# Kernel tuning notes

Measured on AMD Instinct MI355X. Metric: run time of the kernel, lower is better.

The kernel has to match this reference:

```python
import jax, jax.numpy as jnp
from jax import lax
import numpy as np

D_MODEL = 1024
BATCH = 32
SEQ = 2048
DEPTH = 1
DEC_BATCH = 4
DEC_SEQ = 8192

F32 = jnp.float32
RMS_EPS = 1e-6
N_MEM = 256
MLA_HEADS = 8
MLA_NOPE = 64
MLA_ROPE = 32
MLA_QK = MLA_NOPE + MLA_ROPE
MLA_V = 64
Q_LORA = 384
KV_LORA = 256
ROPE_THETA = 10000.0
Q_BLOCK = 128
RW_HEADS = 8
RW_HEAD = 64
RW_DIM = RW_HEADS * RW_HEAD
DECAY_LORA = 64
AAA_LORA = 64
GATE_LORA = 128
RW_COLS = 3 * RW_DIM + 2 * DECAY_LORA + 2 * AAA_LORA + GATE_LORA
LNX_EPS = 64e-5
X_HEADS = 4
X_HEAD = 128
X_DIM = X_HEADS * X_HEAD
N_BRANCH = 3
MLA_COLS = Q_LORA + KV_LORA + MLA_ROPE
IN_COLS = MLA_COLS + RW_COLS + X_DIM + N_BRANCH * D_MODEL
D_FF = 2816


def rms_norm(x, g, eps=RMS_EPS):
    xf = x.astype(F32)
    y = xf * lax.rsqrt(jnp.mean(xf * xf, axis=-1, keepdims=True) + eps)
    return (y * g.astype(F32)).astype(x.dtype)


def shift_prev(x):
    return jnp.pad(x, ((0, 0), (1, 0), (0, 0)))[:, :-1]


def shift_next(x):
    return jnp.pad(x, ((0, 0), (0, 1), (0, 0)))[:, 1:]


def rope(x, T):
    half = MLA_ROPE // 2
    inv = jnp.power(ROPE_THETA, -jnp.arange(half, dtype=F32) / half)
    ang = jnp.arange(T, dtype=F32)[:, None] * inv[None, :]
    cos = jnp.cos(ang)[None, :, None, :]
    sin = jnp.sin(ang)[None, :, None, :]
    x1 = x[..., :half].astype(F32)
    x2 = x[..., half:].astype(F32)
    return jnp.concatenate([x1 * cos - x2 * sin, x2 * cos + x1 * sin], axis=-1).astype(x.dtype)


def blocked_attention(q, k, v, scale):
    B, T, H, Dq = q.shape
    nb = T // Q_BLOCK
    qb = jnp.moveaxis(q.reshape(B, nb, Q_BLOCK, H, Dq), 1, 0)

    def one(qblk):
        s = jnp.einsum('bqhd,bkhd->bhqk', qblk, k).astype(F32) * scale
        p = jax.nn.softmax(s, axis=-1)
        return jnp.einsum('bhqk,bkhd->bqhd', p.astype(v.dtype), v)

    o = lax.map(one, qb)
    return jnp.moveaxis(o, 0, 1).reshape(B, T, H, v.shape[-1])


def wkv7_scan(r, decay, k, v, kk, b, reverse):
    B, T, H, N = r.shape
    xs = tuple(jnp.moveaxis(a, 1, 0) for a in (r, decay, k, v, kk, b))

    def step(S, inp):
        r_t, w_t, k_t, v_t, kk_t, b_t = inp
        sa = jnp.einsum('bhvk,bhk->bhv', S, kk_t)
        S = S * w_t[:, :, None, :] - sa[..., None] * b_t[:, :, None, :] + v_t[..., None] * k_t[:, :, None, :]
        y = jnp.einsum('bhvk,bhk->bhv', S, r_t)
        return S, y

    S0 = jnp.zeros((B, H, N, N), F32)
    _, ys = lax.scan(step, S0, xs, reverse=reverse)
    return jnp.moveaxis(ys, 0, 1)


def rwkv7_direction(r, k, v, kk, wl, al, w0, w2, a0, a2, k_a, r_k, reverse):
    B, T, _ = r.shape
    hs = lambda t: t.reshape(B, T, RW_HEADS, RW_HEAD)
    w = -jax.nn.softplus(-(w0.astype(F32) + jnp.tanh(wl) @ w2.astype(F32))) - 0.5
    decay = jnp.exp(-jnp.exp(w))
    a = jax.nn.sigmoid(a0.astype(F32) + al @ a2.astype(F32))
    kd = k * (1.0 + (a - 1.0) * k_a.astype(F32))
    rh, kdh, vh = hs(r), hs(kd), hs(v)
    y = wkv7_scan(rh, hs(decay), kdh, vh, kk, kk * hs(a), reverse)
    bonus = jnp.sum(rh * kdh * r_k.astype(F32), axis=-1, keepdims=True) * vh
    return y + bonus


def encoder_layer(x, mem, p, l):
    B, T, _ = x.shape
    h = rms_norm(x, p['norm_mix_g'][l])
    proj = h @ p['w_in'][l]
    idx = [int(i) for i in np.cumsum([Q_LORA, KV_LORA, MLA_ROPE, RW_COLS, X_DIM])]
    c_q, c_kv, k_r, rw, xq, gate_logits = jnp.split(proj, idx, axis=-1)

    H = MLA_HEADS
    q = (rms_norm(c_q, p['q_norm_g'][l]) @ p['w_uq'][l]).reshape(B, T, H, MLA_QK)
    kv = (rms_norm(c_kv, p['kv_norm_g'][l]) @ p['w_ukv'][l]).reshape(B, T, H, MLA_NOPE + MLA_V)
    k_nope, v_a = kv[..., :MLA_NOPE], kv[..., MLA_NOPE:]
    k = jnp.concatenate([k_nope, jnp.broadcast_to(k_r[:, :, None, :], (B, T, H, MLA_ROPE))], axis=-1)
    q = rms_norm(q, p['mla_qn_g'][l])
    k = rms_norm(k, p['mla_kn_g'][l])
    q = jnp.concatenate([q[..., :MLA_NOPE], rope(q[..., MLA_NOPE:], T)], axis=-1)
    k = jnp.concatenate([k[..., :MLA_NOPE], rope(k[..., MLA_NOPE:], T)], axis=-1)
    o_a = blocked_attention(q, k, v_a, MLA_QK ** -0.5).reshape(B, T, H * MLA_V) @ p['w_o_a'][l]

    rwf = rw.astype(F32)
    rwf = rwf + p['mu_prev'][l].astype(F32) * (shift_prev(rwf) - rwf) + p['mu_next'][l].astype(F32) * (shift_next(rwf) - rwf)
    idx2 = [int(i) for i in np.cumsum([RW_DIM, RW_DIM, RW_DIM, DECAY_LORA, DECAY_LORA, AAA_LORA, AAA_LORA])]
    r7, k7, v7, wl_f, wl_b, al_f, al_b, gl = jnp.split(rwf, idx2, axis=-1)
    kk = (k7 * p['k_k'][l].astype(F32)).reshape(B, T, RW_HEADS, RW_HEAD)
    kk = kk / jnp.maximum(jnp.sqrt(jnp.sum(kk * kk, axis=-1, keepdims=True)), 1e-12)
    y_f = rwkv7_direction(r7, k7, v7, kk, wl_f, al_f, p['w0_f'][l], p['w2_f'][l], p['a0_f'][l], p['a2_f'][l], p['k_a'][l], p['r_k'][l], False)
    y_b = rwkv7_direction(r7, k7, v7, kk, wl_b, al_b, p['w0_b'][l], p['w2_b'][l], p['a0_b'][l], p['a2_b'][l], p['k_a'][l], p['r_k'][l], True)
    y7 = y_f + y_b
    mu = jnp.mean(y7, axis=-1, keepdims=True)
    var = jnp.mean(jnp.square(y7 - mu), axis=-1, keepdims=True)
    y7 = ((y7 - mu) * lax.rsqrt(var + LNX_EPS)).reshape(B, T, RW_DIM)
    y7 = y7 * p['lnx_g'][l].astype(F32) + p['lnx_b'][l].astype(F32)
    g7 = jax.nn.sigmoid(gl) @ p['g2'][l].astype(F32)
    o_b = (y7 * g7).astype(x.dtype) @ p['w_o_b'][l]

    m = rms_norm(mem, p['mem_norm_g'][l])
    mkv = (m @ p['w_mkv'][l]).reshape(B, N_MEM, X_HEADS, 2 * X_HEAD)
    mk, mv = mkv[..., :X_HEAD], mkv[..., X_HEAD:]
    xqh = rms_norm(xq.reshape(B, T, X_HEADS, X_HEAD), p['x_qn_g'][l])
    mk = rms_norm(mk, p['x_kn_g'][l])
    s = jnp.einsum('bqhd,bkhd->bhqk', xqh, mk).astype(F32) * (X_HEAD ** -0.5)
    pr = jax.nn.softmax(s, axis=-1)
    o_c = jnp.einsum('bhqk,bkhd->bqhd', pr.astype(mv.dtype), mv).reshape(B, T, X_DIM) @ p['w_o_c'][l]

    gates = jax.nn.sigmoid(gate_logits.astype(F32)).reshape(B, T, N_BRANCH, D_MODEL).astype(x.dtype)
    merged = gates[:, :, 0] * o_a + gates[:, :, 1] * o_b + gates[:, :, 2] * o_c
    x = x + merged @ p['w_out'][l]

    h2 = rms_norm(x, p['norm_ffn_g'][l])
    up = h2 @ p['w_up'][l]
    u_gate, u_val = up[..., :D_FF], up[..., D_FF:]
    cw = p['conv_w'][l]
    c = cw[0] * shift_prev(u_gate) + cw[1] * u_gate + cw[2] * shift_next(u_gate) + p['conv_b'][l]
    act = jax.nn.gelu(c, approximate=False) * u_val
    return x + act @ p['w_down'][l]


def setup_inputs(seed: int = 0) -> dict:
    key = jax.random.key(seed)
    ks = iter(jax.random.split(key, 64))

    def nrm(shape, scale):
        return jax.random.normal(next(ks), shape, F32) * scale

    def gain(shape):
        return 1.0 + nrm(shape, 0.1)

    L = DEPTH
    return {
        'x_prompt': nrm((BATCH, SEQ, D_MODEL), 1.0),
        'x_sample': nrm((DEC_BATCH, DEC_SEQ, D_MODEL), 1.0),
        'mem_prompt': nrm((BATCH, N_MEM, D_MODEL), 1.0),
        'mem_sample': nrm((DEC_BATCH, N_MEM, D_MODEL), 1.0),
        'norm_mix_g': gain((L, D_MODEL)),
        'w_in': nrm((L, D_MODEL, IN_COLS), D_MODEL ** -0.5),
        'q_norm_g': gain((L, Q_LORA)),
        'w_uq': nrm((L, Q_LORA, MLA_HEADS * MLA_QK), Q_LORA ** -0.5),
        'kv_norm_g': gain((L, KV_LORA)),
        'w_ukv': nrm((L, KV_LORA, MLA_HEADS * (MLA_NOPE + MLA_V)), KV_LORA ** -0.5),
        'mla_qn_g': gain((L, MLA_QK)),
        'mla_kn_g': gain((L, MLA_QK)),
        'w_o_a': nrm((L, MLA_HEADS * MLA_V, D_MODEL), (MLA_HEADS * MLA_V) ** -0.5),
        'mu_prev': 0.3 + nrm((L, RW_COLS), 0.1),
        'mu_next': 0.3 + nrm((L, RW_COLS), 0.1),
        'w0_f': -2.0 + nrm((L, RW_DIM), 1.0),
        'w2_f': nrm((L, DECAY_LORA, RW_DIM), 0.5 * DECAY_LORA ** -0.5),
        'a0_f': nrm((L, RW_DIM), 0.1),
        'a2_f': nrm((L, AAA_LORA, RW_DIM), 0.5 * AAA_LORA ** -0.5),
        'w0_b': -2.0 + nrm((L, RW_DIM), 1.0),
        'w2_b': nrm((L, DECAY_LORA, RW_DIM), 0.5 * DECAY_LORA ** -0.5),
        'a0_b': nrm((L, RW_DIM), 0.1),
        'a2_b': nrm((L, AAA_LORA, RW_DIM), 0.5 * AAA_LORA ** -0.5),
        'g2': nrm((L, GATE_LORA, RW_DIM), GATE_LORA ** -0.5),
        'k_k': 0.85 + nrm((L, RW_DIM), 0.05),
        'k_a': 1.0 + nrm((L, RW_DIM), 0.1),
        'r_k': nrm((L, RW_HEADS, RW_HEAD), 0.1),
        'lnx_g': gain((L, RW_DIM)),
        'lnx_b': nrm((L, RW_DIM), 0.02),
        'w_o_b': nrm((L, RW_DIM, D_MODEL), RW_DIM ** -0.5),
        'mem_norm_g': gain((L, D_MODEL)),
        'w_mkv': nrm((L, D_MODEL, 2 * X_DIM), D_MODEL ** -0.5),
        'x_qn_g': gain((L, X_HEAD)),
        'x_kn_g': gain((L, X_HEAD)),
        'w_o_c': nrm((L, X_DIM, D_MODEL), X_DIM ** -0.5),
        'w_out': nrm((L, D_MODEL, D_MODEL), D_MODEL ** -0.5),
        'norm_ffn_g': gain((L, D_MODEL)),
        'w_up': nrm((L, D_MODEL, 2 * D_FF), D_MODEL ** -0.5),
        'conv_w': nrm((L, 3, D_FF), 3 ** -0.5),
        'conv_b': nrm((L, D_FF), 0.02),
        'w_down': nrm((L, D_FF, D_MODEL), D_FF ** -0.5),
    }


def reference(x_prompt, x_sample, mem_prompt, mem_sample, norm_mix_g, w_in, q_norm_g, w_uq, kv_norm_g, w_ukv,
              mla_qn_g, mla_kn_g, w_o_a, mu_prev, mu_next, w0_f, w2_f, a0_f, a2_f, w0_b, w2_b, a0_b, a2_b,
              g2, k_k, k_a, r_k, lnx_g, lnx_b, w_o_b, mem_norm_g, w_mkv, x_qn_g, x_kn_g, w_o_c, w_out,
              norm_ffn_g, w_up, conv_w, conv_b, w_down):
    p = dict(norm_mix_g=norm_mix_g, w_in=w_in, q_norm_g=q_norm_g, w_uq=w_uq, kv_norm_g=kv_norm_g, w_ukv=w_ukv,
             mla_qn_g=mla_qn_g, mla_kn_g=mla_kn_g, w_o_a=w_o_a, mu_prev=mu_prev, mu_next=mu_next,
             w0_f=w0_f, w2_f=w2_f, a0_f=a0_f, a2_f=a2_f, w0_b=w0_b, w2_b=w2_b, a0_b=a0_b, a2_b=a2_b,
             g2=g2, k_k=k_k, k_a=k_a, r_k=r_k, lnx_g=lnx_g, lnx_b=lnx_b, w_o_b=w_o_b,
             mem_norm_g=mem_norm_g, w_mkv=w_mkv, x_qn_g=x_qn_g, x_kn_g=x_kn_g, w_o_c=w_o_c, w_out=w_out,
             norm_ffn_g=norm_ffn_g, w_up=w_up, conv_w=conv_w, conv_b=conv_b, w_down=w_down)
    y_prompt = x_prompt
    y_sample = x_sample
    for l in range(DEPTH):
        y_prompt = encoder_layer(y_prompt, mem_prompt, p, l)
        y_sample = encoder_layer(y_sample, mem_sample, p, l)
    return (y_prompt, y_sample)
```

## Files before the change

kernel.hip:

```cpp
#include <hip/hip_runtime.h>
#include <hip/hip_cooperative_groups.h>
#include <cstdio>
#include <cstdint>
namespace cg = cooperative_groups;

typedef unsigned short u16;
typedef __attribute__((ext_vector_type(8))) short bf16x8;
typedef __attribute__((ext_vector_type(16))) float f32x16;

#ifndef MEGA
#define MEGA 1
#endif

constexpr int NT = 98304;
constexpr int NTP = 65536;
constexpr int NMEMROWS = 9216;
constexpr int NTHREADS = 256;
constexpr int LDS_BYTES = 73728;

constexpr size_t OFF_CTL = 0;
constexpr size_t OFF_WIN = 4096;
constexpr size_t OFF_WUQ = OFF_WIN + (size_t)6272 * 1024 * 2;
constexpr size_t OFF_WUKV = OFF_WUQ + (size_t)768 * 384 * 2;
constexpr size_t OFF_WOA = OFF_WUKV + (size_t)1024 * 256 * 2;
constexpr size_t OFF_WOB = OFF_WOA + (size_t)1024 * 768 * 2;
constexpr size_t OFF_WOC = OFF_WOB + (size_t)1024 * 512 * 2;
constexpr size_t OFF_WMKV = OFF_WOC + (size_t)1024 * 512 * 2;
constexpr size_t OFF_WOUT = OFF_WMKV + (size_t)2048 * 1024 * 2;
constexpr size_t OFF_WUP = OFF_WOUT + (size_t)1024 * 1024 * 2;
constexpr size_t OFF_WDOWN = OFF_WUP + (size_t)5632 * 1024 * 2;
constexpr size_t OFF_G2 = OFF_WDOWN + (size_t)1024 * 2816 * 2;
constexpr size_t OFF_W2F = OFF_G2 + (size_t)512 * 128 * 2;
constexpr size_t OFF_W2B = OFF_W2F + 65536;
constexpr size_t OFF_A2F = OFF_W2B + 65536;
constexpr size_t OFF_A2B = OFF_A2F + 65536;
constexpr size_t OFF_H = 50331648;
static_assert(OFF_A2B + 65536 <= OFF_H, "weights overflow");
constexpr size_t OFF_CQKV = OFF_H + (size_t)NT * 1024 * 2;
constexpr size_t OFF_RW = OFF_CQKV + (size_t)NT * 672 * 2;
constexpr size_t OFF_XQ = OFF_RW + (size_t)NT * 1920 * 2;
constexpr size_t OFF_MH = OFF_XQ + (size_t)NT * 512 * 2;
constexpr size_t OFF_MKV = OFF_MH + (size_t)NMEMROWS * 1024 * 2;
constexpr size_t OFF_MK = OFF_MKV + (size_t)NMEMROWS * 2048 * 2;
constexpr size_t OFF_MVT = OFF_MK + (size_t)NMEMROWS * 512 * 2;
constexpr size_t OFF_YB = OFF_MVT + (size_t)NMEMROWS * 512 * 2;
constexpr size_t WS_END = OFF_YB + (size_t)NT * 512 * 2;
static_assert(WS_END <= (size_t)1073741824, "workspace overflow");
constexpr size_t OFF_YF = OFF_CQKV;
constexpr size_t OFF_MERGED = OFF_RW;
constexpr size_t OFF_ACT = OFF_CQKV;
static_assert((size_t)NT * 2816 * 2 <= OFF_MH - OFF_CQKV, "act overflow");
constexpr size_t DO_Q = 0;
constexpr size_t DO_K = (size_t)NT * 768 * 2;
constexpr size_t DO_VT = DO_K + (size_t)NT * 768 * 2;

struct Params {
  const float* in[41];
  float* out;
  unsigned char* ws;
  int lo, hi;
};

typedef __bf16 bf16x2_t __attribute__((ext_vector_type(2)));
typedef float f32x2_t __attribute__((ext_vector_type(2)));
__device__ __forceinline__ unsigned pack2(float a, float b) {
  f32x2_t f = {a, b};
  bf16x2_t h = __builtin_convertvector(f, bf16x2_t);
  return __builtin_bit_cast(unsigned, h);
}
__device__ __forceinline__ u16 f2bf(float f) { return (u16)(pack2(f, f) & 0xffffu); }
__device__ __forceinline__ float bf2f(u16 b) { return __uint_as_float(((unsigned)b) << 16); }
__device__ __forceinline__ float bflo(unsigned u) { return __uint_as_float(u << 16); }
__device__ __forceinline__ float bfhi(unsigned u) { return __uint_as_float(u & 0xffff0000u); }

template <int CTRL>
__device__ __forceinline__ float dppf(float v) {
  return __int_as_float(__builtin_amdgcn_mov_dpp(__float_as_int(v), CTRL, 0xF, 0xF, true));
}
__device__ __forceinline__ float sum16(float v) {
  v += dppf<0xB1>(v);
  v += dppf<0x4E>(v);
  v += dppf<0x141>(v);
  v += dppf<0x140>(v);
  return v;
}
__device__ __forceinline__ float sum8(float v) {
  v += dppf<0xB1>(v);
  v += dppf<0x4E>(v);
  v += dppf<0x141>(v);
  return v;
}
__device__ __forceinline__ float wave_sum(float v) {
  v = sum16(v);
  v += __shfl_xor(v, 16);
  v += __shfl_xor(v, 32);
  return v;
}
__device__ __forceinline__ float sigmoidf_(float x) { return 1.f / (1.f + __expf(-x)); }

__device__ __forceinline__ void tok_seq(int g, int& seq, int& start, int& T) {
  if (g < NTP) { seq = g >> 11; start = seq << 11; T = 2048; }
  else { int s = (g - NTP) >> 13; seq = 32 + s; start = NTP + (s << 13); T = 8192; }
}
__device__ __forceinline__ size_t vt_base(int seq) {
  return seq < 32 ? (size_t)seq * (512 * 2048) : (size_t)32 * 512 * 2048 + (size_t)(seq - 32) * (512 * 8192);
}

struct Acc { f32x16 a[2][2]; };
constexpr int LROW = 72;
constexpr int LTILE = 128 * LROW;

__device__ __forceinline__ void acc_zero(Acc& acc) {
#pragma unroll
  for (int i = 0; i < 2; i++)
#pragma unroll
    for (int j = 0; j < 2; j++)
#pragma unroll
      for (int r = 0; r < 16; r++) acc.a[i][j][r] = 0.f;
}

__device__ __forceinline__ void gemm_compute(Acc& acc, const u16* lds, int b) {
  const int lane = threadIdx.x & 63, wave = threadIdx.x >> 6, wm = wave >> 1, wn = wave & 1;
  const u16* A = lds + b * (2 * LTILE) + (64 * wm + (lane & 31)) * LROW + 8 * (lane >> 5);
  const u16* B = lds + b * (2 * LTILE) + LTILE + (64 * wn + (lane & 31)) * LROW + 8 * (lane >> 5);
#pragma unroll
  for (int s = 0; s < 4; s++) {
    bf16x8 a0 = *(const bf16x8*)(A + 16 * s);
    bf16x8 a1 = *(const bf16x8*)(A + 32 * LROW + 16 * s);
    bf16x8 b0 = *(const bf16x8*)(B + 16 * s);
    bf16x8 b1 = *(const bf16x8*)(B + 32 * LROW + 16 * s);
    acc.a[0][0] = __builtin_amdgcn_mfma_f32_32x32x16_bf16(a0, b0, acc.a[0][0], 0, 0, 0);
    acc.a[0][1] = __builtin_amdgcn_mfma_f32_32x32x16_bf16(a0, b1, acc.a[0][1], 0, 0, 0);
    acc.a[1][0] = __builtin_amdgcn_mfma_f32_32x32x16_bf16(a1, b0, acc.a[1][0], 0, 0, 0);
    acc.a[1][1] = __builtin_amdgcn_mfma_f32_32x32x16_bf16(a1, b1, acc.a[1][1], 0, 0, 0);
  }
}

template <bool SINGLE = false, bool DEEP = true>
__device__ __forceinline__ void gemm_main(Acc& acc, u16* lds, const u16* pa0, const u16* pa1, const u16* pa2,
                                          const u16* pa3, const u16* pb0, const u16* pb1, const u16* pb2,
                                          const u16* pb3, int K) {
  const int tid = threadIdx.x;
  const int lr = tid >> 3, lk = (tid & 7) * 8;
  uint4 xa0, xa1, xa2, xa3, xb0, xb1, xb2, xb3;
  uint4 ya0, ya1, ya2, ya3, yb0, yb1, yb2, yb3;
  const int nk = K >> 6;
#define GLOAD(S, k0)                                                                         \
  S##a0 = *(const uint4*)(pa0 + (k0) + lk); S##a1 = *(const uint4*)(pa1 + (k0) + lk);         \
  S##a2 = *(const uint4*)(pa2 + (k0) + lk); S##a3 = *(const uint4*)(pa3 + (k0) + lk);         \
  S##b0 = *(const uint4*)(pb0 + (k0) + lk); S##b1 = *(const uint4*)(pb1 + (k0) + lk);         \
  S##b2 = *(const uint4*)(pb2 + (k0) + lk); S##b3 = *(const uint4*)(pb3 + (k0) + lk);
#define SSTORE(S, b)                                                                         \
  {                                                                                          \
    u16* A_ = lds + (b) * (2 * LTILE) + lr * LROW + lk;                                      \
    u16* B_ = A_ + LTILE;                                                                    \
    *(uint4*)(A_) = S##a0; *(uint4*)(A_ + 32 * LROW) = S##a1;                                \
    *(uint4*)(A_ + 64 * LROW) = S##a2; *(uint4*)(A_ + 96 * LROW) = S##a3;                    \
    *(uint4*)(B_) = S##b0; *(uint4*)(B_ + 32 * LROW) = S##b1;                                \
    *(uint4*)(B_ + 64 * LROW) = S##b2; *(uint4*)(B_ + 96 * LROW) = S##b3;                    \
  }
  if (!DEEP) {
    GLOAD(x, 0)
    SSTORE(x, 0)
    __syncthreads();
    for (int kt = 0; kt < nk; kt++) {
      if (kt + 1 < nk) { GLOAD(x, (kt + 1) * 64) }
      gemm_compute(acc, lds, SINGLE ? 0 : (kt & 1));
      if (SINGLE) __syncthreads();
      if (kt + 1 < nk) { SSTORE(x, SINGLE ? 0 : ((kt + 1) & 1)) }
      __syncthreads();
    }
    return;
  }
  GLOAD(x, 0)
  GLOAD(y, 64)
  SSTORE(x, 0)
  __syncthreads();
  for (int kt = 0; kt < nk; kt += 2) {
    if (kt + 2 < nk) { GLOAD(x, (kt + 2) * 64) }
    __builtin_amdgcn_sched_barrier(0);
    gemm_compute(acc, lds, 0);
    if (SINGLE) __syncthreads();
    SSTORE(y, SINGLE ? 0 : 1)
    __syncthreads();
    if (kt + 3 < nk) { GLOAD(y, (kt + 3) * 64) }
    __builtin_amdgcn_sched_barrier(0);
    gemm_compute(acc, lds, SINGLE ? 0 : 1);
    if (SINGLE) __syncthreads();
    if (kt + 2 < nk) { SSTORE(x, 0) }
    __syncthreads();
  }
#undef GLOAD
#undef SSTORE
}

template <bool SINGLE = false, bool DEEP = true>
__device__ __forceinline__ void gemm_lin(Acc& acc, u16* lds, const u16* A, long lda, const u16* B, long ldb, int K) {
  const int lr = threadIdx.x >> 3;
  gemm_main<SINGLE, DEEP>(acc, lds, A + (long)lr * lda, A + (long)(lr + 32) * lda, A + (long)(lr + 64) * lda,
            A + (long)(lr + 96) * lda, B + (long)lr * ldb, B + (long)(lr + 32) * ldb, B + (long)(lr + 64) * ldb,
            B + (long)(lr + 96) * ldb, K);
}

template <class F>
__device__ __forceinline__ void epi_each(const Acc& acc, F f) {
  const int lane = threadIdx.x & 63, wave = threadIdx.x >> 6, wm = wave >> 1, wn = wave & 1;
#pragma unroll
  for (int i = 0; i < 2; i++)
#pragma unroll
    for (int j = 0; j < 2; j++)
#pragma unroll
      for (int g = 0; g < 4; g++) {
        int r0 = 64 * wm + 32 * i + 8 * g + 4 * (lane >> 5);
        int c = 64 * wn + 32 * j + (lane & 31);
        f(r0, c, acc.a[i][j][4 * g + 0], acc.a[i][j][4 * g + 1], acc.a[i][j][4 * g + 2], acc.a[i][j][4 * g + 3]);
      }
}

__device__ __forceinline__ void store_bf16_pairs(u16* colbase, long ld, int c, float v0, float v1, float v2, float v3) {
  const bool odd = c & 1;
  const float sA = odd ? v0 : v2, sB = odd ? v1 : v3;
  const float rA = dppf<0xB1>(sA), rB = dppf<0xB1>(sB);
  if (!odd) {
    *(unsigned*)(colbase) = pack2(v0, rA);
    *(unsigned*)(colbase + ld) = pack2(v1, rB);
  } else {
    *(unsigned*)(colbase + 2 * ld - 1) = pack2(rA, v2);
    *(unsigned*)(colbase + 3 * ld - 1) = pack2(rB, v3);
  }
}

__device__ __forceinline__ bool tile_map(int k, int MT, int NTL, int& mt, int& nt) {
  const int G = gridDim.x;
  if (G & 7) {
    int it = blockIdx.x + k * G;
    if (it >= MT * NTL) return false;
    mt = it / NTL; nt = it % NTL;
    return true;
  }
  const int xcd = blockIdx.x & 7, lb = blockIdx.x >> 3, nbx = G >> 3;
  const int mtx0 = (MT * xcd) >> 3, mtx1 = (MT * (xcd + 1)) >> 3, MTX = mtx1 - mtx0;
  const int idx = lb + k * nbx;
  if (idx >= MTX * NTL) return false;
  const int mg0 = idx / (8 * NTL);
  const int base = mg0 * 8;
  const int gsz = (MTX - base) < 8 ? (MTX - base) : 8;
  const int rem = idx - mg0 * 8 * NTL;
  nt = rem / gsz;
  mt = mtx0 + base + rem % gsz;
  return true;
}

template <class NMap, class KMap>
__device__ __forceinline__ void cvtw(const float* __restrict__ W, int srcN, u16* __restrict__ Wt, int dN, int dK,
                     const float* __restrict__ gain, NMap nmap, KMap kmap, long gtid, long gsz) {
  const int kch = dK >> 3;
  const long total = (long)dN * kch;
  for (long i = gtid; i < total; i += gsz) {
    int n = (int)(i % dN), kc = (int)(i / dN);
    int sn = nmap(n);
    float v[8];
#pragma unroll
    for (int j = 0; j < 8; j++) {
      int sk = kmap(kc * 8 + j);
      float x = 0.f;
      if (sn >= 0 && sk >= 0) {
        x = W[(long)sk * srcN + sn];
        if (gain) x *= gain[sk];
      }
      v[j] = x;
    }
    uint4 o;
    o.x = pack2(v[0], v[1]); o.y = pack2(v[2], v[3]); o.z = pack2(v[4], v[5]); o.w = pack2(v[6], v[7]);
    *(uint4*)(Wt + (long)n * dK + kc * 8) = o;
  }
}

__device__ __forceinline__ void phase0(const Params& P) {
  const long gtid = (long)blockIdx.x * NTHREADS + threadIdx.x, gsz = (long)gridDim.x * NTHREADS;
  unsigned char* ws = P.ws;
  if (gtid == 0) { ((unsigned*)(ws + OFF_CTL))[0] = 0u; ((unsigned*)(ws + OFF_CTL))[16] = 0u; }
  auto idn = [](int n) { return n; };
  cvtw(P.in[5], 6176, (u16*)(ws + OFF_WIN), 6272, 1024, P.in[4],
       [](int n) {
         if (n < 640) return n;
         if (n < 2560) return 672 + (n - 640);
         if (n < 3072) return 2592 + (n - 2560);
         if (n < 3104) return 640 + (n - 3072);
         if (n < 3200) return -1;
         return 3104 + (n - 3200);
       },
       idn, gtid, gsz);
  cvtw(P.in[7], 768, (u16*)(ws + OFF_WUQ), 768, 384, P.in[6], idn, idn, gtid, gsz);
  cvtw(P.in[9], 1024, (u16*)(ws + OFF_WUKV), 1024, 256, P.in[8], idn, idn, gtid, gsz);
  cvtw(P.in[12], 1024, (u16*)(ws + OFF_WOA), 1024, 768, nullptr, idn,
       [](int k) { int h = k / 96, d = k % 96; return d < 64 ? h * 64 + d : -1; }, gtid, gsz);
  cvtw(P.in[29], 1024, (u16*)(ws + OFF_WOB), 1024, 512, nullptr, idn, idn, gtid, gsz);
  cvtw(P.in[34], 1024, (u16*)(ws + OFF_WOC), 1024, 512, nullptr, idn, idn, gtid, gsz);
  cvtw(P.in[31], 1024, (u16*)(ws + OFF_WMKV), 1024, 1024, P.in[30], idn, idn, gtid, gsz);
  cvtw(P.in[35], 1024, (u16*)(ws + OFF_WOUT), 1024, 1024, nullptr, idn, idn, gtid, gsz);
  cvtw(P.in[37], 5632, (u16*)(ws + OFF_WUP), 5632, 1024, P.in[36],
       [](int n) { int t = n >> 7, w = n & 127; return w < 64 ? t * 64 + w : 2816 + t * 64 + (w - 64); }, idn, gtid, gsz);
  cvtw(P.in[40], 1024, (u16*)(ws + OFF_WDOWN), 1024, 2816, nullptr, idn, idn, gtid, gsz);
  cvtw(P.in[23], 512, (u16*)(ws + OFF_G2), 512, 128, nullptr, idn, idn, gtid, gsz);
  cvtw(P.in[16], 512, (u16*)(ws + OFF_W2F), 512, 64, nullptr, idn, idn, gtid, gsz);
  cvtw(P.in[20], 512, (u16*)(ws + OFF_W2B), 512, 64, nullptr, idn, idn, gtid, gsz);
  cvtw(P.in[18], 512, (u16*)(ws + OFF_A2F), 512, 64, nullptr, idn, idn, gtid, gsz);
  cvtw(P.in[22], 512, (u16*)(ws + OFF_A2B), 512, 64, nullptr, idn, idn, gtid, gsz);
}

__device__ __forceinline__ void norm_row(const float* __restrict__ src, u16* __restrict__ dst) {
  const int lane = threadIdx.x & 63;
  float4 v0 = *(const float4*)(src + lane * 4);
  float4 v1 = *(const float4*)(src + 256 + lane * 4);
  float4 v2 = *(const float4*)(src + 512 + lane * 4);
  float4 v3 = *(const float4*)(src + 768 + lane * 4);
  float ss = v0.x * v0.x + v0.y * v0.y + v0.z * v0.z + v0.w * v0.w + v1.x * v1.x + v1.y * v1.y + v1.z * v1.z +
             v1.w * v1.w + v2.x * v2.x + v2.y * v2.y + v2.z * v2.z + v2.w * v2.w + v3.x * v3.x + v3.y * v3.y +
             v3.z * v3.z + v3.w * v3.w;
  ss = wave_sum(ss);
  float r = rsqrtf(ss * (1.f / 1024.f) + 1e-6f);
  uint2 o;
  o.x = pack2(v0.x * r, v0.y * r); o.y = pack2(v0.z * r, v0.w * r); *(uint2*)(dst + lane * 4) = o;
  o.x = pack2(v1.x * r, v1.y * r); o.y = pack2(v1.z * r, v1.w * r); *(uint2*)(dst + 256 + lane * 4) = o;
  o.x = pack2(v2.x * r, v2.y * r); o.y = pack2(v2.z * r, v2.w * r); *(uint2*)(dst + 512 + lane * 4) = o;
  o.x = pack2(v3.x * r, v3.y * r); o.y = pack2(v3.z * r, v3.w * r); *(uint2*)(dst + 768 + lane * 4) = o;
}

__device__ __forceinline__ void phase0b(const Params& P) {
  const int wave = threadIdx.x >> 6;
  u16* H = (u16*)(P.ws + OFF_H);
  u16* MH = (u16*)(P.ws + OFF_MH);
  for (int row = blockIdx.x * 4 + wave; row < NT + NMEMROWS; row += gridDim.x * 4) {
    if (row < NT) {
      const float* src = row < NTP ? P.in[0] + (size_t)row * 1024 : P.in[1] + (size_t)(row - NTP) * 1024;
      norm_row(src, H + (size_t)row * 1024);
    } else {
      int mr = row - NT;
      const float* src = mr < 8192 ? P.in[2] + (size_t)mr * 1024 : P.in[3] + (size_t)(mr - 8192) * 1024;
      norm_row(src, MH + (size_t)mr * 1024);
    }
  }
}

__device__ __forceinline__ void phase1(const Params& P, u16* lds) {
  unsigned char* ws = P.ws;
  const u16* H = (const u16*)(ws + OFF_H);
  const u16* Win = (const u16*)(ws + OFF_WIN);
  u16* CQKV = (u16*)(ws + OFF_CQKV);
  u16* RW = (u16*)(ws + OFF_RW);
  u16* XQ = (u16*)(ws + OFF_XQ);
  for (int kk_ = 0;; kk_++) {
    int mt, nt;
    if (!tile_map(kk_, 768, 25, mt, nt)) break;
    Acc acc; acc_zero(acc);
    {
      int m0 = mt * 128, n0 = nt * 128;
      gemm_lin(acc, lds, H + (size_t)m0 * 1024, 1024, Win + (size_t)n0 * 1024, 1024, 1024);
      epi_each(acc, [&](int r0, int c, float v0, float v1, float v2, float v3) {
        int n = n0 + c;
        u16* dst; int ld;
        if (n < 640) { dst = CQKV + n; ld = 672; }
        else if (n < 2560) { dst = RW + (n - 640); ld = 1920; }
        else if (n < 3072) { dst = XQ + (n - 2560); ld = 512; }
        else if (n < 3104) { dst = CQKV + 640 + (n - 3072); ld = 672; }
        else return;
        store_bf16_pairs(dst + (size_t)(m0 + r0) * ld, ld, c, v0, v1, v2, v3);
      });
    }
  }
  for (int i2 = blockIdx.x; i2 < 72 * 8; i2 += gridDim.x) {
    Acc acc; acc_zero(acc);
    {
      int mt = i2 / 8, nt = i2 % 8;
      int m0 = mt * 128, n0 = nt * 128;
      gemm_lin(acc, lds, (const u16*)(ws + OFF_MH) + (size_t)m0 * 1024, 1024, (const u16*)(ws + OFF_WMKV) + (size_t)n0 * 1024, 1024, 1024);
      u16* MKV = (u16*)(ws + OFF_MKV);
      epi_each(acc, [&](int r0, int c, float v0, float v1, float v2, float v3) {
        u16* dst = MKV + (size_t)(m0 + r0) * 1024 + n0 + c;
        dst[0] = f2bf(v0); dst[1024] = f2bf(v1); dst[2048] = f2bf(v2); dst[3072] = f2bf(v3);
      });
    }
  }
}

__device__ __forceinline__ void phase2(const Params& P, u16* lds) {
  unsigned char* ws = P.ws;
  const u16* CQKV = (const u16*)(ws + OFF_CQKV);
  u16* Q = (u16*)((unsigned char*)P.out + DO_Q);
  u16* Kb = (u16*)((unsigned char*)P.out + DO_K);
  u16* Vt = (u16*)((unsigned char*)P.out + DO_VT);
  __shared__ float rstd_s[128];
  const int tid = threadIdx.x;
  for (int it = blockIdx.x; it < 768 * 14; it += gridDim.x) {
    int mt = it / 14, nt = it % 14;
    int m0 = mt * 128;
    const bool isq = nt < 6;
    {
      int r = tid >> 1, hf = tid & 1;
      const u16* src = CQKV + (size_t)(m0 + r) * 672 + (isq ? hf * 192 : 384 + hf * 128);
      int nch = isq ? 24 : 16;
      float ss = 0.f;
      for (int c = 0; c < nch; c++) {
        uint4 u = *(const uint4*)(src + c * 8);
        float a;
        a = bflo(u.x); ss += a * a; a = bfhi(u.x); ss += a * a;
        a = bflo(u.y); ss += a * a; a = bfhi(u.y); ss += a * a;
        a = bflo(u.z); ss += a * a; a = bfhi(u.z); ss += a * a;
        a = bflo(u.w); ss += a * a; a = bfhi(u.w); ss += a * a;
      }
      ss += dppf<0xB1>(ss);
      if (hf == 0) rstd_s[r] = rsqrtf(ss / (isq ? 384.f : 256.f) + 1e-6f);
    }
    __syncthreads();
    Acc acc; acc_zero(acc);
    if (isq) {
      int n0 = nt * 128;
      gemm_lin(acc, lds, CQKV + (size_t)m0 * 672, 672, (const u16*)(ws + OFF_WUQ) + (size_t)n0 * 384, 384, 384);
      epi_each(acc, [&](int r0, int c, float v0, float v1, float v2, float v3) {
        store_bf16_pairs(Q + (size_t)(m0 + r0) * 768 + n0 + c, 768, c, v0 * rstd_s[r0], v1 * rstd_s[r0 + 1],
                         v2 * rstd_s[r0 + 2], v3 * rstd_s[r0 + 3]);
      });
    } else {
      int head = nt - 6;
      int n0 = head * 128;
      gemm_lin(acc, lds, CQKV + (size_t)m0 * 672 + 384, 672, (const u16*)(ws + OFF_WUKV) + (size_t)n0 * 256, 256, 256);
      int seq, start, T;
      tok_seq(m0, seq, start, T);
      u16* vtb = Vt + vt_base(seq) + (size_t)head * 64 * T + (m0 - start);
      epi_each(acc, [&](int r0, int c, float v0, float v1, float v2, float v3) {
        v0 *= rstd_s[r0]; v1 *= rstd_s[r0 + 1]; v2 *= rstd_s[r0 + 2]; v3 *= rstd_s[r0 + 3];
        if (c < 64) {
          u16* dst = Kb + (size_t)(m0 + r0) * 768 + head * 96 + c;
          dst[0] = f2bf(v0); dst[768] = f2bf(v1); dst[1536] = f2bf(v2); dst[2304] = f2bf(v3);
// ... 502 lines not shown
    scan_item<1>(P, ldsb, sl, head, dir, 0);
  }
#endif
  __syncthreads();
  unsigned* ctr2 = (unsigned*)(P.ws + OFF_CTL) + 16;
  while (true) {
    __syncthreads();
    if (threadIdx.x == 0) s_item = (int)atomicAdd(ctr2, 1u);
    __syncthreads();
    const int idx = s_item;
    if (idx >= 3072) break;
    int mt = idx >> 2, head = idx & 3;
    int seq, start, T;
    tok_seq(mt * 128, seq, start, T);
    const size_t tok0 = (size_t)mt * 128;
    attn_item<128, 128, false, false>(lds, XQ + tok0 * 512 + head * 128, 512, MK + (size_t)(seq * 4 + head) * 256 * 128, 128,
                                      MVT + (size_t)(seq * 4 + head) * 128 * 256, 256, 256, P.in[32],
                                      0.08838834764831845f * LOG2E, 0, XQ + tok0 * 512 + head * 128, 512);
  }
}

__device__ __forceinline__ void phase5(const Params& P, u16* lds) {
  __shared__ float st_mean[256], st_rstd[256];
  unsigned char* ws = P.ws;
  const u16* RW = (const u16*)(ws + OFF_RW);
  const u16* YF = (const u16*)(ws + OFF_YF);
  u16* YB = (u16*)(ws + OFF_YB);
  const u16* G2 = (const u16*)(ws + OFF_G2);
  const float* mup = P.in[13] + 1792;
  const float* mun = P.in[14] + 1792;
  const float* lng = P.in[27];
  const float* lnb = P.in[28];
  const int tid = threadIdx.x;
  for (int it = blockIdx.x; it < 768 * 4; it += gridDim.x) {
    int mt = it >> 2, nt = it & 3;
    int m0 = mt * 128, n0 = nt * 128;
    int seq, start, T;
    tok_seq(m0, seq, start, T);
    {
      int r = tid >> 1, hh = tid & 1;
      const u16* pf = YF + (size_t)(m0 + r) * 512 + n0 + hh * 64;
      const u16* pb = YB + (size_t)(m0 + r) * 512 + n0 + hh * 64;
      float sm = 0.f, sq = 0.f;
      for (int c = 0; c < 8; c++) {
        uint4 a = *(const uint4*)(pf + 8 * c), b = *(const uint4*)(pb + 8 * c);
        float y;
        y = bflo(a.x) + bflo(b.x); sm += y; sq += y * y; y = bfhi(a.x) + bfhi(b.x); sm += y; sq += y * y;
        y = bflo(a.y) + bflo(b.y); sm += y; sq += y * y; y = bfhi(a.y) + bfhi(b.y); sm += y; sq += y * y;
        y = bflo(a.z) + bflo(b.z); sm += y; sq += y * y; y = bfhi(a.z) + bfhi(b.z); sm += y; sq += y * y;
        y = bflo(a.w) + bflo(b.w); sm += y; sq += y * y; y = bfhi(a.w) + bfhi(b.w); sm += y; sq += y * y;
      }
      float mean = sm * (1.f / 64.f);
      float var = fmaxf(sq * (1.f / 64.f) - mean * mean, 0.f);
      st_mean[tid] = mean;
      st_rstd[tid] = rsqrtf(var + 64e-5f);
    }
    {
      const int lr = tid >> 3, lk = (tid & 7) * 8;
#pragma unroll
      for (int kb = 0; kb < 2; kb++) {
#pragma unroll
        for (int i = 0; i < 4; i++) {
          int r = lr + 32 * i;
          int t = m0 + r - start;
          float v[8];
          mix8(RW + (size_t)(m0 + r) * 1920 + 1792 + kb * 64 + lk, t > 0, t < T - 1, mup + kb * 64 + lk, mun + kb * 64 + lk, v);
          uint4 u;
          u.x = pack2(sigmoidf_(v[0]), sigmoidf_(v[1])); u.y = pack2(sigmoidf_(v[2]), sigmoidf_(v[3]));
          u.z = pack2(sigmoidf_(v[4]), sigmoidf_(v[5])); u.w = pack2(sigmoidf_(v[6]), sigmoidf_(v[7]));
          *(uint4*)(lds + kb * (2 * LTILE) + r * LROW + lk) = u;
          *(uint4*)(lds + kb * (2 * LTILE) + LTILE + r * LROW + lk) = *(const uint4*)(G2 + (size_t)(n0 + r) * 128 + kb * 64 + lk);
        }
      }
    }
    __syncthreads();
    Acc acc; acc_zero(acc);
    gemm_compute(acc, lds, 0);
    gemm_compute(acc, lds, 1);
    epi_each(acc, [&](int r0, int c, float v0, float v1, float v2, float v3) {
      int hh = c >> 6;
      float g = lng[n0 + c], b = lnb[n0 + c];
      float vv[4] = {v0, v1, v2, v3};
#pragma unroll
      for (int k = 0; k < 4; k++) {
        size_t o = (size_t)(m0 + r0 + k) * 512 + n0 + c;
        float y = bf2f(YF[o]) + bf2f(YB[o]);
        int si = (r0 + k) * 2 + hh;
        float yn = (y - st_mean[si]) * st_rstd[si] * g + b;
        YB[o] = f2bf(yn * vv[k]);
      }
    });
    __syncthreads();
  }
}

__device__ __forceinline__ void merge_branch(Acc& mg, u16* lds, const u16* Hrow, const u16* Wg_rows, const u16* Abr,
                                             const u16* Wbr, int Kb) {
  unsigned* G = (unsigned*)(lds + 2 * LTILE);
  {
    Acc acc; acc_zero(acc);
    gemm_lin<false, false>(acc, lds, Hrow, 1024, Wg_rows, 1024, 1024);
#pragma unroll
    for (int i = 0; i < 2; i++)
#pragma unroll
      for (int j = 0; j < 2; j++)
#pragma unroll
        for (int r = 0; r < 8; r++)
          G[((i * 2 + j) * 8 + r) * 256 + threadIdx.x] = pack2(sigmoidf_(acc.a[i][j][2 * r]), sigmoidf_(acc.a[i][j][2 * r + 1]));
  }
  Acc acc; acc_zero(acc);
  gemm_lin<true, false>(acc, lds, Abr, Kb, Wbr, Kb, Kb);
#pragma unroll
  for (int i = 0; i < 2; i++)
#pragma unroll
    for (int j = 0; j < 2; j++)
#pragma unroll
      for (int r = 0; r < 8; r++) {
        unsigned g = G[((i * 2 + j) * 8 + r) * 256 + threadIdx.x];
        mg.a[i][j][2 * r] += bflo(g) * acc.a[i][j][2 * r];
        mg.a[i][j][2 * r + 1] += bfhi(g) * acc.a[i][j][2 * r + 1];
      }
  __syncthreads();
}
__device__ __forceinline__ void phase6(const Params& P, u16* lds) {
  unsigned char* ws = P.ws;
  const u16* H = (const u16*)(ws + OFF_H);
  const u16* Wg = (const u16*)(ws + OFF_WIN) + (size_t)3200 * 1024;
  u16* MG = (u16*)(ws + OFF_MERGED);
  const u16* A0 = (const u16*)((unsigned char*)P.out + DO_Q);
  const u16* A1 = (const u16*)(ws + OFF_YB);
  const u16* A2 = (const u16*)(ws + OFF_XQ);
  const u16* W0 = (const u16*)(ws + OFF_WOA);
  const u16* W1 = (const u16*)(ws + OFF_WOB);
  const u16* W2 = (const u16*)(ws + OFF_WOC);
  for (int kk_ = 0;; kk_++) {
    int mt, nt;
    if (!tile_map(kk_, 768, 8, mt, nt)) break;
    int m0 = mt * 128, n0 = nt * 128;
    Acc mg; acc_zero(mg);
    const u16* Hrow = H + (size_t)m0 * 1024;
#pragma nounroll
    for (int br = 0; br < 3; br++) {
      const u16* Ab = br == 0 ? A0 + (size_t)m0 * 768 : (br == 1 ? A1 + (size_t)m0 * 512 : A2 + (size_t)m0 * 512);
      const u16* Wb = br == 0 ? W0 + (size_t)n0 * 768 : (br == 1 ? W1 + (size_t)n0 * 512 : W2 + (size_t)n0 * 512);
      merge_branch(mg, lds, Hrow, Wg + (size_t)(br * 1024 + n0) * 1024, Ab, Wb, br == 0 ? 768 : 512);
    }
    epi_each(mg, [&](int r0, int c, float v0, float v1, float v2, float v3) {
      store_bf16_pairs(MG + (size_t)(m0 + r0) * 1024 + n0 + c, 1024, c, v0, v1, v2, v3);
    });
  }
}

__device__ __forceinline__ void phase7(const Params& P, u16* lds) {
  unsigned char* ws = P.ws;
  const u16* MG = (const u16*)(ws + OFF_MERGED);
  const u16* W = (const u16*)(ws + OFF_WOUT);
  for (int kk_ = 0;; kk_++) {
    int mt, nt;
    if (!tile_map(kk_, 768, 8, mt, nt)) break;
    int m0 = mt * 128, n0 = nt * 128;
    Acc acc; acc_zero(acc);
    gemm_lin(acc, lds, MG + (size_t)m0 * 1024, 1024, W + (size_t)n0 * 1024, 1024, 1024);
    const float* xin = m0 < NTP ? P.in[0] + (size_t)m0 * 1024 : P.in[1] + (size_t)(m0 - NTP) * 1024;
    float* xo = P.out + (size_t)m0 * 1024;
    epi_each(acc, [&](int r0, int c, float v0, float v1, float v2, float v3) {
      size_t o = (size_t)r0 * 1024 + n0 + c;
      xo[o] = xin[o] + v0; xo[o + 1024] = xin[o + 1024] + v1; xo[o + 2048] = xin[o + 2048] + v2; xo[o + 3072] = xin[o + 3072] + v3;
    });
  }
}

__device__ __forceinline__ void phase8(const Params& P) {
  const int wave = threadIdx.x >> 6;
  u16* H = (u16*)(P.ws + OFF_H);
  for (int row = blockIdx.x * 4 + wave; row < NT; row += gridDim.x * 4)
    norm_row(P.out + (size_t)row * 1024, H + (size_t)row * 1024);
}

__device__ __forceinline__ float erf_as(float x) {
  const float ax = fabsf(x);
  const float t = __builtin_amdgcn_rcpf(1.f + 0.3275911f * ax);
  const float y = ((((1.061405429f * t - 1.453152027f) * t + 1.421413741f) * t - 0.284496736f) * t + 0.254829592f) * t;
  const float r = 1.f - y * __builtin_amdgcn_exp2f(-ax * ax * 1.4426950408889634f);
  return copysignf(r, x);
}
__device__ __forceinline__ void phase9(const Params& P, u16* lds) {
  unsigned char* ws = P.ws;
  const u16* H = (const u16*)(ws + OFF_H);
  const u16* W = (const u16*)(ws + OFF_WUP);
  u16* ACT = (u16*)(ws + OFF_ACT);
  const float* cw = P.in[38];
  const float* cb = P.in[39];
  float* Lf = (float*)lds;
  const int tid = threadIdx.x, lane = tid & 63, wave = tid >> 6, wm = wave >> 1, wn = wave & 1;
  for (int kk_ = 0;; kk_++) {
    int mt, nt;
    if (!tile_map(kk_, 808, 44, mt, nt)) break;
    int start, T, ti;
    if (mt < 544) { int s = mt / 17; ti = mt % 17; start = s * 2048; T = 2048; }
    else { int m2 = mt - 544; int s = m2 / 66; ti = m2 % 66; start = NTP + s * 8192; T = 8192; }
    const int p0 = 126 * ti - 1;
    const int lr = tid >> 3;
    const u16* pa[4];
#pragma unroll
    for (int i = 0; i < 4; i++) {
      int p = p0 + lr + 32 * i;
      p = p < 0 ? 0 : (p > T - 1 ? T - 1 : p);
      pa[i] = H + (size_t)(start + p) * 1024;
    }
    const u16* Bt = W + (size_t)nt * 128 * 1024;
    Acc acc; acc_zero(acc);
    gemm_main(acc, lds, pa[0], pa[1], pa[2], pa[3], Bt + (size_t)lr * 1024, Bt + (size_t)(lr + 32) * 1024,
              Bt + (size_t)(lr + 64) * 1024, Bt + (size_t)(lr + 96) * 1024, 1024);
    {
      float* dst = Lf + wn * 8192;
#pragma unroll
      for (int i = 0; i < 2; i++)
#pragma unroll
        for (int j = 0; j < 2; j++)
#pragma unroll
          for (int r = 0; r < 16; r++) {
            int rr = 64 * wm + 32 * i + (r & 3) + 8 * (r >> 2) + 4 * (lane >> 5);
            dst[rr * 64 + 32 * j + (lane & 31)] = acc.a[i][j][r];
          }
    }
    __syncthreads();
    {
      const int c = tid & 63, rgp = tid >> 6;
      const int col = nt * 64 + c;
      const float w0 = cw[col], w1 = cw[2816 + col], w2 = cw[2 * 2816 + col], bb = cb[col];
      int rbeg = rgp * 32; if (rbeg < 1) rbeg = 1;
      int rend = rgp * 32 + 32; if (rend > 127) rend = 127;
      auto gval = [&](int r) { int p = p0 + r; return (p >= 0 && p < T) ? Lf[r * 64 + c] : 0.f; };
      float gp = gval(rbeg - 1), gc = gval(rbeg);
      for (int r = rbeg; r < rend; r++) {
        float gn = gval(r + 1);
        int p = p0 + r;
        if (p < T) {
          float cc = w0 * gp + w1 * gc + w2 * gn + bb;
          float a = 0.5f * cc * (1.f + erf_as(cc * 0.70710678118654752f)) * Lf[8192 + r * 64 + c];
          ACT[(size_t)(start + p) * 2816 + col] = f2bf(a);
        }
        gp = gc; gc = gn;
      }
    }
    __syncthreads();
  }
}

__device__ __forceinline__ void phase10(const Params& P, u16* lds) {
  unsigned char* ws = P.ws;
  const u16* ACT = (const u16*)(ws + OFF_ACT);
  const u16* W = (const u16*)(ws + OFF_WDOWN);
  for (int kk_ = 0;; kk_++) {
    int mt, nt;
    if (!tile_map(kk_, 768, 8, mt, nt)) break;
    int m0 = mt * 128, n0 = nt * 128;
    Acc acc; acc_zero(acc);
    gemm_lin(acc, lds, ACT + (size_t)m0 * 2816, 2816, W + (size_t)n0 * 2816, 2816, 2816);
    float* xo = P.out + (size_t)m0 * 1024;
    epi_each(acc, [&](int r0, int c, float v0, float v1, float v2, float v3) {
      size_t o = (size_t)r0 * 1024 + n0 + c;
      xo[o] += v0; xo[o + 1024] += v1; xo[o + 2048] += v2; xo[o + 3072] += v3;
    });
  }
}

constexpr int NPHASE = 11;
__global__ void __launch_bounds__(NTHREADS, 2) fwd_kernel(Params P) {
  extern __shared__ __attribute__((aligned(16))) unsigned char dlds[];
  cg::grid_group grid = cg::this_grid();
  u16* lds = (u16*)dlds;
#ifndef REPMASK
#define REPMASK 0
#endif
#define PH(k, call)                                   \
  if (P.lo <= (k) && (k) < P.hi) {                    \
    call;                                             \
    if ((REPMASK >> (k)) & 1) { grid.sync(); call; }  \
    if ((k) + 1 < P.hi) grid.sync();                  \
  }
  PH(0, (phase0(P), phase0b(P)))
  PH(1, phase1(P, lds))
  PH(2, phase2(P, lds))
  PH(3, phase3(P))
  PH(4, phase4(P, dlds))
  PH(5, phase5(P, lds))
  PH(6, phase6(P, lds))
  PH(7, phase7(P, lds))
  PH(8, phase8(P))
  PH(9, phase9(P, lds))
  PH(10, phase10(P, lds))
#undef PH
}

extern "C" void kernel_launch(void* const* d_in, const int* in_sizes, int n_in, void* d_out, int out_size, void* d_ws,
                              size_t ws_size, hipStream_t stream) {
  static int grid_blocks = 0;
  if (!grid_blocks) {
    int dev = 0, cus = 0, per_cu = 0;
    hipGetDevice(&dev);
    hipDeviceGetAttribute(&cus, hipDeviceAttributeMultiprocessorCount, dev);
    hipFuncSetAttribute((const void*)fwd_kernel, hipFuncAttributeMaxDynamicSharedMemorySize, LDS_BYTES);
    hipOccupancyMaxActiveBlocksPerMultiprocessor(&per_cu, (const void*)fwd_kernel, NTHREADS, LDS_BYTES);
    if (per_cu < 1) per_cu = 1;
    if (per_cu > 2) per_cu = 2;
    grid_blocks = cus * per_cu;
    if (ws_size < WS_END) fprintf(stderr, "workspace too small: %zu < %zu\n", ws_size, (size_t)WS_END);
  }
  if (ws_size < WS_END) return;
  Params p{};
  for (int i = 0; i < 41; i++) p.in[i] = (const float*)d_in[i];
  p.out = (float*)d_out;
  p.ws = (unsigned char*)d_ws;
#if MEGA
  p.lo = 0; p.hi = NPHASE;
  void* args[] = {&p};
  hipError_t e = hipLaunchCooperativeKernel((const void*)fwd_kernel, dim3(grid_blocks), dim3(NTHREADS), args, LDS_BYTES, stream);
  if (e != hipSuccess) fprintf(stderr, "cooperative launch failed: %s (grid %d)\n", hipGetErrorString(e), grid_blocks);
#else
#ifndef PHMAX
#define PHMAX 11
#endif
  for (int k = 0; k < PHMAX; k++) {
    p.lo = k; p.hi = k + 1;
    hipLaunchKernelGGL(fwd_kernel, dim3(grid_blocks), dim3(NTHREADS), LDS_BYTES, stream, p);
  }
#endif
}
```

Before: 11.28 ms.

## Fuse FFN RMSNorm into out-projection epilogue and up-projection row scaling

The separate phase 8 RMSNorm pass and its grid barrier are removed. Phase 7's epilogue now writes the unnormalised bf16 residual into H and accumulates per-row sums of squares through shared and global atomics. Phase 9 applies the row rstd to the GEMM accumulator instead. This saves one full read of the fp32 output and one grid sync, in exchange for atomics, an extra bf16 store in the epilogue, and rounding the unnormalised values to bf16. The norm gain must already be folded into w_up for results to stay correct.

```diff
diff --git a/kernel.hip b/kernel.hip
--- a/kernel.hip
+++ b/kernel.hip
@@ -34,8 +34,9 @@
 constexpr size_t OFF_W2B = OFF_W2F + 65536;
 constexpr size_t OFF_A2F = OFF_W2B + 65536;
 constexpr size_t OFF_A2B = OFF_A2F + 65536;
+constexpr size_t OFF_RS = OFF_A2B + 65536;
 constexpr size_t OFF_H = 50331648;
-static_assert(OFF_A2B + 65536 <= OFF_H, "weights overflow");
+static_assert(OFF_RS + (size_t)NT * 4 <= OFF_H, "rs");
 constexpr size_t OFF_CQKV = OFF_H + (size_t)NT * 1024 * 2;
 constexpr size_t OFF_RW = OFF_CQKV + (size_t)NT * 672 * 2;
 constexpr size_t OFF_XQ = OFF_RW + (size_t)NT * 1920 * 2;
@@ -280,6 +281,7 @@
   const long gtid = (long)blockIdx.x * NTHREADS + threadIdx.x, gsz = (long)gridDim.x * NTHREADS;
   unsigned char* ws = P.ws;
   if (gtid == 0) { ((unsigned*)(ws + OFF_CTL))[0] = 0u; ((unsigned*)(ws + OFF_CTL))[16] = 0u; }
+  { float* rsz = (float*)(ws + OFF_RS); for (long e = gtid; e < NT; e += gsz) rsz[e] = 0.f; }
   auto idn = [](int n) { return n; };
   cvtw(P.in[5], 6176, (u16*)(ws + OFF_WIN), 6272, 1024, P.in[4],
        [](int n) {
@@ -1088,21 +1090,35 @@
 }
 
 __device__ __forceinline__ void phase7(const Params& P, u16* lds) {
+  __shared__ float rs_s[128];
   unsigned char* ws = P.ws;
   const u16* MG = (const u16*)(ws + OFF_MERGED);
   const u16* W = (const u16*)(ws + OFF_WOUT);
+  u16* HB = (u16*)(ws + OFF_H);
+  float* RS = (float*)(ws + OFF_RS);
+  const int tid = threadIdx.x, lane = tid & 63;
   for (int kk_ = 0;; kk_++) {
     int mt, nt;
     if (!tile_map(kk_, 768, 8, mt, nt)) break;
     int m0 = mt * 128, n0 = nt * 128;
+    if (tid < 128) rs_s[tid] = 0.f;
     Acc acc; acc_zero(acc);
     gemm_lin(acc, lds, MG + (size_t)m0 * 1024, 1024, W + (size_t)n0 * 1024, 1024, 1024);
     const float* xin = m0 < NTP ? P.in[0] + (size_t)m0 * 1024 : P.in[1] + (size_t)(m0 - NTP) * 1024;
     float* xo = P.out + (size_t)m0 * 1024;
     epi_each(acc, [&](int r0, int c, float v0, float v1, float v2, float v3) {
       size_t o = (size_t)r0 * 1024 + n0 + c;
-      xo[o] = xin[o] + v0; xo[o + 1024] = xin[o + 1024] + v1; xo[o + 2048] = xin[o + 2048] + v2; xo[o + 3072] = xin[o + 3072] + v3;
+      const float y0 = xin[o] + v0, y1 = xin[o + 1024] + v1, y2 = xin[o + 2048] + v2, y3 = xin[o + 3072] + v3;
+      xo[o] = y0; xo[o + 1024] = y1; xo[o + 2048] = y2; xo[o + 3072] = y3;
+      store_bf16_pairs(HB + (size_t)(m0 + r0) * 1024 + n0 + c, 1024, c, y0, y1, y2, y3);
+      const float s0 = sum16(y0 * y0), s1 = sum16(y1 * y1), s2 = sum16(y2 * y2), s3 = sum16(y3 * y3);
+      if ((lane & 15) == 0) {
+        atomicAdd(&rs_s[r0], s0); atomicAdd(&rs_s[r0 + 1], s1); atomicAdd(&rs_s[r0 + 2], s2); atomicAdd(&rs_s[r0 + 3], s3);
+      }
     });
+    __syncthreads();
+    if (tid < 128) atomicAdd(&RS[m0 + tid], rs_s[tid]);
+    __syncthreads();
   }
 }
 
@@ -1128,6 +1144,8 @@
   const float* cw = P.in[38];
   const float* cb = P.in[39];
   float* Lf = (float*)lds;
+  __shared__ float rstd9[128];
+  const float* RS = (const float*)(ws + OFF_RS);
   const int tid = threadIdx.x, lane = tid & 63, wave = tid >> 6, wm = wave >> 1, wn = wave & 1;
   for (int kk_ = 0;; kk_++) {
     int mt, nt;
@@ -1145,6 +1163,11 @@
       pa[i] = H + (size_t)(start + p) * 1024;
     }
     const u16* Bt = W + (size_t)nt * 128 * 1024;
+    if (tid < 128) {
+      int p = p0 + tid;
+      p = p < 0 ? 0 : (p > T - 1 ? T - 1 : p);
+      rstd9[tid] = rsqrtf(RS[start + p] * (1.f / 1024.f) + 1e-6f);
+    }
     Acc acc; acc_zero(acc);
     gemm_main(acc, lds, pa[0], pa[1], pa[2], pa[3], Bt + (size_t)lr * 1024, Bt + (size_t)(lr + 32) * 1024,
               Bt + (size_t)(lr + 64) * 1024, Bt + (size_t)(lr + 96) * 1024, 1024);
@@ -1157,7 +1180,7 @@
 #pragma unroll
           for (int r = 0; r < 16; r++) {
             int rr = 64 * wm + 32 * i + (r & 3) + 8 * (r >> 2) + 4 * (lane >> 5);
-            dst[rr * 64 + 32 * j + (lane & 31)] = acc.a[i][j][r];
+            dst[rr * 64 + 32 * j + (lane & 31)] = acc.a[i][j][r] * rstd9[rr];
           }
     }
     __syncthreads();
@@ -1224,7 +1247,6 @@
   PH(5, phase5(P, lds))
   PH(6, phase6(P, lds))
   PH(7, phase7(P, lds))
-  PH(8, phase8(P))
   PH(9, phase9(P, lds))
   PH(10, phase10(P, lds))
 #undef PH
```

Result: no change. 11.20 ms (-0.7%).
